# Kernel optimization log

Measured on AMD Instinct MI355X. Metric: run time of the kernel, lower is better.

Reference implementation:

```python
import jax, jax.numpy as jnp
from jax import lax

D_MODEL = 1024
BATCH = 4
SEQ = 4096
DEPTH = 1
DEC_BATCH = 128
DEC_SEQ = 8
PAST_LEN = 16384

LRU_WIDTH = D_MODEL
LRU_BLOCKS = 16
LRU_BLOCK = LRU_WIDTH // LRU_BLOCKS
CONV_WIDTH = 4
LRU_C = 8.0
N_HEADS = 16
N_KV_HEADS = 4
HEAD_DIM = 64
GROUP = N_HEADS // N_KV_HEADS
Q_WIDTH = N_HEADS * HEAD_DIM
KV_WIDTH = N_KV_HEADS * HEAD_DIM
WINDOW = 128
ATTN_BLOCK = 128
PEER_HEADS = 8
N_KEYS = 128
N_EXPERTS = N_KEYS * N_KEYS
KEY_DIM = 128
PEER_TOPK = 16
N_ACTIVE = PEER_HEADS * PEER_TOPK
PEER_CHUNK = 128
IN_SPLITS = (LRU_WIDTH, LRU_WIDTH, Q_WIDTH, KV_WIDTH, KV_WIDTH, D_MODEL, D_MODEL)
IN_COLS = LRU_WIDTH * 2 + Q_WIDTH + KV_WIDTH * 2 + D_MODEL * 2
EPS = 1e-6
NEG_INF = -1e30


def _rmsnorm(x, g):
    xf = x.astype(jnp.float32)
    y = xf * lax.rsqrt(jnp.mean(xf * xf, axis=-1, keepdims=True) + EPS)
    return (y * g.astype(jnp.float32)).astype(x.dtype)


def _split_in(z):
    parts, start = [], 0
    for w in IN_SPLITS:
        parts.append(z[..., start:start + w])
        start += w
    return parts


def _alibi_slopes():
    return 2.0 ** (-8.0 * jnp.arange(1, N_HEADS + 1, dtype=jnp.float32) / N_HEADS)


def _causal_conv(xr, buf, w, b):
    T = xr.shape[1]
    full = jnp.concatenate([buf.astype(xr.dtype), xr], axis=1)
    y = sum(full[:, j:j + T] * w[j] for j in range(CONV_WIDTH)) + b
    return y, full[:, -(CONV_WIDTH - 1):]


def _lin_combine(left, right):
    a1, b1 = left
    a2, b2 = right
    return a1 * a2, a2 * b1 + b2


def _rglru(xc, h0, w_a, b_a, w_x, b_x, lam):
    B, T, C = xc.shape
    xb = xc.reshape(B, T, LRU_BLOCKS, LRU_BLOCK)
    r = jax.nn.sigmoid((jnp.einsum('btnj,njk->btnk', xb, w_a).reshape(B, T, C) + b_a).astype(jnp.float32))
    i = jax.nn.sigmoid((jnp.einsum('btnj,njk->btnk', xb, w_x).reshape(B, T, C) + b_x).astype(jnp.float32))
    log_a = LRU_C * r * jax.nn.log_sigmoid(lam.astype(jnp.float32))
    a = jnp.exp(log_a)
    bterm = jnp.sqrt(-jnp.expm1(2.0 * log_a)) * (i * xc.astype(jnp.float32))
    bterm = bterm.at[:, 0].add(a[:, 0] * h0.astype(jnp.float32))
    _, h = lax.associative_scan(_lin_combine, (a, bterm), axis=1)
    return h, h[:, -1]


def _window_attend(q, k, v, qpos, kpos, sinks):
    B, L, Tq = q.shape[:3]
    s = jnp.einsum('blqkgd,blskd->blkgqs', q, k).astype(jnp.float32) * (HEAD_DIM ** -0.5)
    dist = qpos[:, :, None] - kpos[:, None, :]
    valid = (dist >= 0) & (dist <= WINDOW) & (kpos[:, None, :] >= 0)
    slopes = _alibi_slopes().reshape(N_KV_HEADS, GROUP)
    s = s - slopes[None, None, :, :, None, None] * dist.astype(jnp.float32)[None, :, None, None]
    s = jnp.where(valid[None, :, None, None], s, NEG_INF)
    sink = jnp.broadcast_to(sinks.astype(jnp.float32).reshape(1, 1, N_KV_HEADS, GROUP, 1, 1), s.shape[:-1] + (1,))
    p = jax.nn.softmax(jnp.concatenate([s, sink], axis=-1), axis=-1)[..., :-1]
    o = jnp.einsum('blkgqs,blskd->blqkgd', p.astype(v.dtype), v)
    return o.reshape(B, L * Tq, Q_WIDTH)


def _band(t):
    B, S = t.shape[:2]
    tb = t.reshape(B, S // ATTN_BLOCK, ATTN_BLOCK, N_KV_HEADS, HEAD_DIM)
    prev = jnp.concatenate([jnp.zeros_like(tb[:, :1]), tb[:, :-1]], axis=1)
    return jnp.concatenate([prev, tb], axis=2)


def _peer(xn, w_query, sub_keys, expert_u, expert_v):
    B, T, D = xn.shape
    n = B * T
    xt = xn.reshape(n, D)
    qr = (xt @ w_query).reshape(n, PEER_HEADS, 2, KEY_DIM)
    s = jnp.einsum('nhpd,hpkd->nhpk', qr, sub_keys).astype(jnp.float32)
    s_top, i_top = lax.top_k(s, PEER_TOPK)
    cand = (s_top[:, :, 0, :, None] + s_top[:, :, 1, None, :]).reshape(n, PEER_HEADS, PEER_TOPK * PEER_TOPK)
    cand_idx = (i_top[:, :, 0, :, None] * N_KEYS + i_top[:, :, 1, None, :]).reshape(n, PEER_HEADS, PEER_TOPK * PEER_TOPK)
    best, pos = lax.top_k(cand, PEER_TOPK)
    idx = jnp.take_along_axis(cand_idx, pos, axis=-1).reshape(n, N_ACTIVE)
    g = jax.nn.softmax(best, axis=-1).reshape(n, N_ACTIVE).astype(xt.dtype)
    pad = (-n) % PEER_CHUNK
    xt_p = jnp.pad(xt, ((0, pad), (0, 0))).reshape(-1, PEER_CHUNK, D)
    idx_p = jnp.pad(idx, ((0, pad), (0, 0))).reshape(-1, PEER_CHUNK, N_ACTIVE)
    g_p = jnp.pad(g, ((0, pad), (0, 0))).reshape(-1, PEER_CHUNK, N_ACTIVE)

    def expert_block(args):
        xc, ic, gc = args
        act = jax.nn.gelu(jnp.einsum('cd,ced->ce', xc, expert_u[ic])) * gc
        return jnp.einsum('ce,ced->cd', act, expert_v[ic])

    out = lax.map(expert_block, (xt_p, idx_p, g_p)).reshape(-1, D)[:n]
    return out.reshape(B, T, D)


def _layer(x, conv_buf, h0, k_past, v_past, norm1_g, w_in, conv_w, conv_b, rg_w_a, rg_b_a, rg_w_x, rg_b_x,
           rg_lambda, q_norm_g, k_norm_g, attn_sinks, w_branch_lru, w_branch_attn, w_out, norm2_g,
           peer_w_query, peer_sub_keys, expert_u, expert_v):
    B, T, _ = x.shape
    xn = _rmsnorm(x, norm1_g)
    xr, gr, q, k, v, ga, gb = _split_in(xn @ w_in)
    xc, new_conv = _causal_conv(xr, conv_buf, conv_w, conv_b)
    h, h_last = _rglru(xc, h0, rg_w_a, rg_b_a, rg_w_x, rg_b_x, rg_lambda)
    lru_out = h.astype(x.dtype) * jax.nn.gelu(gr)
    q = _rmsnorm(q.reshape(B, T, N_KV_HEADS, GROUP, HEAD_DIM), q_norm_g)
    k = _rmsnorm(k.reshape(B, T, N_KV_HEADS, HEAD_DIM), k_norm_g)
    v = v.reshape(B, T, N_KV_HEADS, HEAD_DIM)
    if k_past is None:
        nb = T // ATTN_BLOCK
        start = jnp.arange(nb)[:, None] * ATTN_BLOCK
        qpos = start + jnp.arange(ATTN_BLOCK)[None]
        kpos = start - ATTN_BLOCK + jnp.arange(2 * ATTN_BLOCK)[None]
        qb = q.reshape(B, nb, ATTN_BLOCK, N_KV_HEADS, GROUP, HEAD_DIM)
        attn = _window_attend(qb, _band(k), _band(v), qpos, kpos, attn_sinks)
        new_k, new_v = k[:, -WINDOW:], v[:, -WINDOW:]
    else:
        kk = jnp.concatenate([k_past.astype(k.dtype), k], axis=1)
        vv = jnp.concatenate([v_past.astype(v.dtype), v], axis=1)
        qpos = (PAST_LEN + jnp.arange(T))[None]
        kpos = (PAST_LEN - WINDOW + jnp.arange(WINDOW + T))[None]
        attn = _window_attend(q[:, None], kk[:, None], vv[:, None], qpos, kpos, attn_sinks)
        new_k, new_v = kk[:, -WINDOW:], vv[:, -WINDOW:]
    merged = jax.nn.sigmoid(ga) * (lru_out @ w_branch_lru) + jax.nn.sigmoid(gb) * (attn @ w_branch_attn)
    hres = x + merged @ w_out
    y = hres + _peer(_rmsnorm(hres, norm2_g), peer_w_query, peer_sub_keys, expert_u, expert_v)
    return y, new_conv, h_last, new_k, new_v


def setup_inputs(seed: int = 0) -> dict:
    key = jax.random.key(seed)
    ks = jax.random.split(key, 32)
    f32 = jnp.float32
    nrm = lambda k, shape, scale: jax.random.normal(k, shape, f32) * scale
    u = jax.random.uniform(ks[14], (DEPTH, LRU_WIDTH), f32, minval=0.9, maxval=0.999)
    sg = u ** (1.0 / LRU_C)
    lam = jnp.log(sg) - jnp.log1p(-sg)
    return {
        'x_prompt': nrm(ks[0], (BATCH, SEQ, D_MODEL), 1.0),
        'x_sample': nrm(ks[1], (DEC_BATCH, DEC_SEQ, D_MODEL), 1.0),
        'cache_conv': nrm(ks[2], (DEPTH, DEC_BATCH, CONV_WIDTH - 1, LRU_WIDTH), 1.0),
        'state_lru': nrm(ks[3], (DEPTH, DEC_BATCH, LRU_WIDTH), 0.5),
        'cache_k': nrm(ks[4], (DEPTH, DEC_BATCH, WINDOW, N_KV_HEADS, HEAD_DIM), 1.0),
        'cache_v': nrm(ks[5], (DEPTH, DEC_BATCH, WINDOW, N_KV_HEADS, HEAD_DIM), 1.0),
        'norm1_g': 1.0 + nrm(ks[6], (DEPTH, D_MODEL), 0.02),
        'w_in': nrm(ks[7], (DEPTH, D_MODEL, IN_COLS), D_MODEL ** -0.5),
        'conv_w': nrm(ks[8], (DEPTH, CONV_WIDTH, LRU_WIDTH), CONV_WIDTH ** -0.5),
        'conv_b': nrm(ks[9], (DEPTH, LRU_WIDTH), 0.01),
        'rg_w_a': nrm(ks[10], (DEPTH, LRU_BLOCKS, LRU_BLOCK, LRU_BLOCK), LRU_BLOCK ** -0.5),
        'rg_b_a': nrm(ks[11], (DEPTH, LRU_WIDTH), 0.01),
        'rg_w_x': nrm(ks[12], (DEPTH, LRU_BLOCKS, LRU_BLOCK, LRU_BLOCK), LRU_BLOCK ** -0.5),
        'rg_b_x': nrm(ks[13], (DEPTH, LRU_WIDTH), 0.01),
        'rg_lambda': lam,
        'q_norm_g': 1.0 + nrm(ks[15], (DEPTH, HEAD_DIM), 0.02),
        'k_norm_g': 1.0 + nrm(ks[16], (DEPTH, HEAD_DIM), 0.02),
        'attn_sinks': nrm(ks[17], (DEPTH, N_HEADS), 0.5),
        'w_branch_lru': nrm(ks[18], (DEPTH, LRU_WIDTH, D_MODEL), LRU_WIDTH ** -0.5),
        'w_branch_attn': nrm(ks[19], (DEPTH, Q_WIDTH, D_MODEL), Q_WIDTH ** -0.5),
        'w_out': nrm(ks[20], (DEPTH, D_MODEL, D_MODEL), D_MODEL ** -0.5),
        'norm2_g': 1.0 + nrm(ks[21], (DEPTH, D_MODEL), 0.02),
        'peer_w_query': nrm(ks[22], (DEPTH, D_MODEL, PEER_HEADS * 2 * KEY_DIM), D_MODEL ** -0.5),
        'peer_sub_keys': nrm(ks[23], (DEPTH, PEER_HEADS, 2, N_KEYS, KEY_DIM), KEY_DIM ** -0.5),
        'expert_u': nrm(ks[24], (DEPTH, N_EXPERTS, D_MODEL), D_MODEL ** -0.5),
        'expert_v': nrm(ks[25], (DEPTH, N_EXPERTS, D_MODEL), 0.1),
    }


def reference(x_prompt, x_sample, cache_conv, state_lru, cache_k, cache_v, norm1_g, w_in, conv_w, conv_b,
              rg_w_a, rg_b_a, rg_w_x, rg_b_x, rg_lambda, q_norm_g, k_norm_g, attn_sinks, w_branch_lru,
              w_branch_attn, w_out, norm2_g, peer_w_query, peer_sub_keys, expert_u, expert_v):
    yp, ys = x_prompt, x_sample
    conv_p, lru_p, k_p, v_p = [], [], [], []
    conv_s, lru_s, k_s, v_s = [], [], [], []
    for l in range(DEPTH):
        lp = (norm1_g[l], w_in[l], conv_w[l], conv_b[l], rg_w_a[l], rg_b_a[l], rg_w_x[l], rg_b_x[l],
              rg_lambda[l], q_norm_g[l], k_norm_g[l], attn_sinks[l], w_branch_lru[l], w_branch_attn[l],
              w_out[l], norm2_g[l], peer_w_query[l], peer_sub_keys[l], expert_u[l], expert_v[l])
        zero_buf = jnp.zeros((yp.shape[0], CONV_WIDTH - 1, LRU_WIDTH), yp.dtype)
        zero_h = jnp.zeros((yp.shape[0], LRU_WIDTH), jnp.float32)
        yp, c, h, kw, vw = _layer(yp, zero_buf, zero_h, None, None, *lp)
        conv_p.append(c); lru_p.append(h); k_p.append(kw); v_p.append(vw)
        ys, c, h, kw, vw = _layer(ys, cache_conv[l], state_lru[l], cache_k[l], cache_v[l], *lp)
        conv_s.append(c); lru_s.append(h); k_s.append(kw); v_s.append(vw)
    new_conv_p, new_lru_p = jnp.stack(conv_p), jnp.stack(lru_p)
    new_k_p, new_v_p = jnp.stack(k_p), jnp.stack(v_p)
    new_conv_s, new_lru_s = jnp.stack(conv_s), jnp.stack(lru_s)
    new_k_s, new_v_s = jnp.stack(k_s), jnp.stack(v_s)
    return (yp, ys, new_conv_p, new_lru_p, new_k_p, new_v_p, new_conv_s, new_lru_s, new_k_s, new_v_s)
```

## Files before the change

kernel.hip:

```cpp
#include <hip/hip_runtime.h>
#include <hip/hip_cooperative_groups.h>
#include <stdint.h>
#include <cstdio>
namespace cg = cooperative_groups;

typedef unsigned short u16;
typedef __attribute__((ext_vector_type(8))) short bf16x8;
typedef __attribute__((ext_vector_type(4))) float f32x4;

constexpr int D = 1024;
constexpr int NP = 16384;
constexpr int NTOK = 17408;
constexpr int SEQ = 4096;
constexpr int MT = 136;
constexpr float EPS = 1e-6f;

constexpr size_t O_Y = 0;
constexpr size_t O_CONVP = 17825792;
constexpr size_t O_LRUP = O_CONVP + 12288;
constexpr size_t O_KP = O_LRUP + 4096;
constexpr size_t O_VP = O_KP + 131072;
constexpr size_t O_CONVS = O_VP + 131072;
constexpr size_t O_LRUS = O_CONVS + 393216;
constexpr size_t O_KS = O_LRUS + 131072;
constexpr size_t O_VS = O_KS + 4194304;

constexpr size_t W_WTIN = 0;
constexpr size_t W_WTLRU = W_WTIN + (size_t)5632 * 1024 * 2;
constexpr size_t W_WTATTN = W_WTLRU + (size_t)1024 * 1024 * 2;
constexpr size_t W_WTOUT = W_WTATTN + (size_t)1024 * 1024 * 2;
constexpr size_t W_WTQ = W_WTOUT + (size_t)1024 * 1024 * 2;
constexpr size_t W_SK = W_WTQ + (size_t)2048 * 1024 * 2;
constexpr size_t W_RGA = W_SK + (size_t)16 * 128 * 128 * 2;
constexpr size_t W_RGX = W_RGA + (size_t)65536 * 2;
constexpr size_t W_EU = W_RGX + (size_t)65536 * 2;
constexpr size_t W_EV = W_EU + (size_t)16384 * 1024;
constexpr size_t W_ESC = W_EV + (size_t)16384 * 1024;
constexpr size_t W_XN = W_ESC + (size_t)32768 * 4;
constexpr size_t W_ZA = W_XN + (size_t)NTOK * 1024 * 2;
constexpr size_t W_ZB = W_ZA + (size_t)NTOK * 2048 * 2;
constexpr size_t W_AGG = W_ZB + (size_t)NTOK * 1536 * 2;
constexpr size_t W_SSQ = W_AGG + (size_t)128 * 1024 * 2 * 4;
constexpr size_t W_BAR = W_SSQ + (size_t)NTOK * 16 * 4;
constexpr size_t W_Q = W_BAR + (size_t)3456 * 4;
constexpr size_t W_ACT = W_Q + (size_t)8 * 256;
constexpr size_t W_END = W_ACT + (size_t)NTOK * 128 * 4;

constexpr int SMEM_BYTES = 81920;

struct Params {
  const float *x_prompt, *x_sample, *cache_conv, *state_lru, *cache_k, *cache_v, *norm1_g, *w_in, *conv_w,
      *conv_b, *rg_w_a, *rg_b_a, *rg_w_x, *rg_b_x, *rg_lambda, *q_norm_g, *k_norm_g, *attn_sinks,
      *w_branch_lru, *w_branch_attn, *w_out, *norm2_g, *peer_w_query, *peer_sub_keys, *expert_u, *expert_v;
  float* out;
  char* ws;
};

typedef const __attribute__((address_space(4))) Params KParams;
__device__ __forceinline__ KParams* fresh_params() {
  unsigned long long k = (unsigned long long)__builtin_amdgcn_kernarg_segment_ptr();
  asm volatile("" : "+s"(k));
  return (KParams*)k;
}
__device__ __forceinline__ u16 f2bf(float f) {
  uint32_t u = __float_as_uint(f);
  u += 0x7FFFu + ((u >> 16) & 1u);
  return (u16)(u >> 16);
}
__device__ __forceinline__ float bf2f(u16 h) { return __uint_as_float(((uint32_t)h) << 16); }
__device__ __forceinline__ uint32_t pack2(float a, float b) {
  uint32_t r;
  asm("v_cvt_pk_bf16_f32 %0, %1, %2" : "=v"(r) : "v"(a), "v"(b));
  return r;
}
__device__ __forceinline__ uint4 pack8(const float* v) {
  uint4 o;
  o.x = pack2(v[0], v[1]); o.y = pack2(v[2], v[3]); o.z = pack2(v[4], v[5]); o.w = pack2(v[6], v[7]);
  return o;
}
__device__ __forceinline__ void unpack8(uint4 u, float* v) {
  v[0] = __uint_as_float(u.x << 16); v[1] = __uint_as_float(u.x & 0xFFFF0000u);
  v[2] = __uint_as_float(u.y << 16); v[3] = __uint_as_float(u.y & 0xFFFF0000u);
  v[4] = __uint_as_float(u.z << 16); v[5] = __uint_as_float(u.z & 0xFFFF0000u);
  v[6] = __uint_as_float(u.w << 16); v[7] = __uint_as_float(u.w & 0xFFFF0000u);
}
__device__ __forceinline__ float sigmoidf_(float x) { return __builtin_amdgcn_rcpf(1.f + __expf(-x)); }
__device__ __forceinline__ float gelu_tanh(float x) {
  float y = 0.7978845608028654f * (x + 0.044715f * x * x * x);
  float t = 1.f - 2.f * __builtin_amdgcn_rcpf(__expf(2.f * y) + 1.f);
  return 0.5f * x * (1.f + t);
}
__device__ __forceinline__ uint32_t ordf(float f) {
  uint32_t u = __float_as_uint(f);
  return (u & 0x80000000u) ? ~u : (u | 0x80000000u);
}
__device__ __forceinline__ float unordf(uint32_t o) {
  uint32_t u = (o & 0x80000000u) ? (o ^ 0x80000000u) : ~o;
  return __uint_as_float(u);
}
__device__ __forceinline__ unsigned hw_xcc_id() { return (unsigned)__builtin_amdgcn_s_getreg((3 << 11) | 20) & 0xFu; }
__device__ __forceinline__ int opaque_tid() {
  int t = threadIdx.x;
  asm volatile("" : "+v"(t));
  return t;
}
__device__ __forceinline__ const float* xrow(KParams& p, int row) {
  return row < NP ? p.x_prompt + (size_t)row * D : p.x_sample + (size_t)(row - NP) * D;
}

#define INS16(T, V)                                  \
  {                                                  \
    uint32_t _v = (V);                               \
    _Pragma("unroll") for (int _q = 0; _q < 16; _q++) { \
      uint32_t _hi = max(T[_q], _v);                 \
      _v = min(T[_q], _v);                           \
      T[_q] = _hi;                                   \
    }                                                \
  }

#define CE_DESC(A_, B_) { const uint32_t _h = max(A_, B_), _l = min(A_, B_); A_ = _h; B_ = _l; }
__device__ __forceinline__ void sort16_desc(uint32_t (&t)[16]) {
#pragma unroll
  for (int k = 2; k <= 16; k <<= 1) {
#pragma unroll
    for (int j = k >> 1; j > 0; j >>= 1) {
#pragma unroll
      for (int i = 0; i < 16; i++) {
        const int l = i ^ j;
        if (l > i) {
          if ((i & k) == 0) { CE_DESC(t[i], t[l]); } else { CE_DESC(t[l], t[i]); }
        }
      }
    }
  }
}
__device__ __forceinline__ void merge16_desc(uint32_t (&T)[16], const uint32_t (&S)[16]) {
#pragma unroll
  for (int i = 0; i < 16; i++) T[i] = max(T[i], S[15 - i]);
#pragma unroll
  for (int j = 8; j > 0; j >>= 1) {
#pragma unroll
    for (int i = 0; i < 16; i++) {
      const int l = i ^ j;
      if (l > i) { CE_DESC(T[i], T[l]); }
    }
  }
}

__device__ __forceinline__ void transpose_cvt(const float* __restrict__ W, u16* __restrict__ Wt, int K, int N,
                                              size_t gtid, size_t gsz) {
  size_t total = (size_t)N * (K / 8);
  for (size_t c = gtid; c < total; c += gsz) {
    int n = (int)(c % N);
    int kg = (int)(c / N);
    float v[8];
#pragma unroll
    for (int i = 0; i < 8; i++) v[i] = W[(size_t)(kg * 8 + i) * N + n];
    *(uint4*)(Wt + (size_t)n * K + kg * 8) = pack8(v);
  }
}
__device__ __forceinline__ void plain_cvt(const float* __restrict__ S, u16* __restrict__ Dst, size_t n, size_t gtid,
                                          size_t gsz) {
  size_t total = n / 8;
  const float4* s4 = (const float4*)S;
  for (size_t c = gtid; c < total; c += gsz) {
    float4 a = s4[2 * c], b = s4[2 * c + 1];
    float v[8] = {a.x, a.y, a.z, a.w, b.x, b.y, b.z, b.w};
    *(uint4*)(Dst + c * 8) = pack8(v);
  }
}

__device__ __forceinline__ void phase0(KParams& p, char* smem) {
  const int tid = opaque_tid();
  const size_t gtid = (size_t)blockIdx.x * 256 + tid, gsz = (size_t)gridDim.x * 256;
  char* ws = p.ws;
  {
    const int lane = tid & 63;
    const int gw = (int)(gtid >> 6), nw = (int)(gsz >> 6);
    u16* XN = (u16*)(ws + W_XN);
    for (int row = gw; row < NTOK; row += nw) {
      const float4* xr = (const float4*)xrow(p, row);
      float4 v[4];
      float ss = 0.f;
#pragma unroll
      for (int i = 0; i < 4; i++) {
        v[i] = xr[lane + i * 64];
        ss += v[i].x * v[i].x + v[i].y * v[i].y + v[i].z * v[i].z + v[i].w * v[i].w;
      }
#pragma unroll
      for (int o = 32; o > 0; o >>= 1) ss += __shfl_xor(ss, o);
      float rstd = rsqrtf(ss * (1.f / 1024.f) + EPS);
      const float4* g4 = (const float4*)p.norm1_g;
#pragma unroll
      for (int i = 0; i < 4; i++) {
        float4 g = g4[lane + i * 64];
        uint2 o;
        o.x = pack2(v[i].x * rstd * g.x, v[i].y * rstd * g.y);
        o.y = pack2(v[i].z * rstd * g.z, v[i].w * rstd * g.w);
        *(uint2*)(XN + (size_t)row * D + (lane + i * 64) * 4) = o;
// ... 322 lines not shown
  const float sink = p.attn_sinks[hq];
  float qg[2][8];
#pragma unroll
  for (int ks = 0; ks < 2; ks++)
#pragma unroll
    for (int i = 0; i < 8; i++) qg[ks][i] = p.q_norm_g[ks * 32 + quad * 8 + i] * 0.125f;
  const int nsub = sample ? 1 : 4;
  for (int sb = 0; sb < nsub; sb++) {
    const int r0 = sb * 16;
    const int ws0 = r0 < 32 ? r0 : 32;
    bf16x8 qa[2];
    {
      const int qr = sample ? (l15 & 7) : (r0 + l15);
      const u16* src = ZB + (size_t)(rowbase + qr) * 1536 + hq * 64 + quad * 8;
      float q0[8], q1[8];
      unpack8(*(const uint4*)src, q0);
      unpack8(*(const uint4*)(src + 32), q1);
      float ss = 0.f;
#pragma unroll
      for (int i = 0; i < 8; i++) ss += q0[i] * q0[i] + q1[i] * q1[i];
      ss += __shfl_xor(ss, 16);
      ss += __shfl_xor(ss, 32);
      const float rstd = rsqrtf(ss * (1.f / 64.f) + EPS);
#pragma unroll
      for (int i = 0; i < 8; i++) { q0[i] *= rstd * qg[0][i]; q1[i] *= rstd * qg[1][i]; }
      uint4 u0 = pack8(q0), u1 = pack8(q1);
      qa[0] = __builtin_bit_cast(bf16x8, u0);
      qa[1] = __builtin_bit_cast(bf16x8, u1);
    }
    f32x4 s[10];
#pragma unroll
    for (int kt = 0; kt < 10; kt++) {
      const u16* kp = Ks + (ws0 + kt * 16 + l15) * KS_LD + quad * 8;
      bf16x8 b0 = *(const bf16x8*)kp, b1 = *(const bf16x8*)(kp + 32);
      f32x4 z = {0.f, 0.f, 0.f, 0.f};
      z = __builtin_amdgcn_mfma_f32_16x16x32_bf16(qa[0], b0, z, 0, 0, 0);
      s[kt] = __builtin_amdgcn_mfma_f32_16x16x32_bf16(qa[1], b1, z, 0, 0, 0);
    }
    float mx[4] = {-1e30f, -1e30f, -1e30f, -1e30f};
#pragma unroll
    for (int kt = 0; kt < 10; kt++) {
      const int jj = ws0 + kt * 16 + l15;
      const bool posok = sample ? (jj < 136) : (p0 - 128 + jj >= 0);
#pragma unroll
      for (int e = 0; e < 4; e++) {
        const int r = r0 + quad * 4 + e;
        const int dist = r + 128 - jj;
        const bool ok = posok && dist >= 0 && dist <= 128;
        float v = ok ? (s[kt][e] - slope * (float)dist) : -1e30f;
        s[kt][e] = v;
        mx[e] = fmaxf(mx[e], v);
      }
    }
    float sum[4];
#pragma unroll
    for (int e = 0; e < 4; e++) {
      float m = mx[e];
      m = fmaxf(m, __shfl_xor(m, 1));
      m = fmaxf(m, __shfl_xor(m, 2));
      m = fmaxf(m, __shfl_xor(m, 4));
      m = fmaxf(m, __shfl_xor(m, 8));
      m = fmaxf(m, sink);
      mx[e] = m;
      sum[e] = 0.f;
    }
#pragma unroll
    for (int kt = 0; kt < 10; kt++) {
#pragma unroll
      for (int e = 0; e < 4; e++) {
        float pv = __expf(s[kt][e] - mx[e]);
        sum[e] += pv;
        Ps[(quad * 4 + e) * PS_LD + kt * 16 + l15] = f2bf(pv);
      }
    }
#pragma unroll
    for (int e = 0; e < 4; e++) {
      float t = sum[e];
      t += __shfl_xor(t, 1);
      t += __shfl_xor(t, 2);
      t += __shfl_xor(t, 4);
      t += __shfl_xor(t, 8);
      sum[e] = 1.f / (t + __expf(sink - mx[e]));
    }
    __syncthreads();
    f32x4 o[4];
#pragma unroll
    for (int nt = 0; nt < 4; nt++) o[nt] = (f32x4){0.f, 0.f, 0.f, 0.f};
#pragma unroll
    for (int kk = 0; kk < 5; kk++) {
      bf16x8 pa = *(const bf16x8*)(Ps + l15 * PS_LD + kk * 32 + quad * 8);
#pragma unroll
      for (int nt = 0; nt < 4; nt++) {
        bf16x8 vb = *(const bf16x8*)(Vt + (nt * 16 + l15) * VT_LD + ws0 + kk * 32 + quad * 8);
        o[nt] = __builtin_amdgcn_mfma_f32_16x16x32_bf16(pa, vb, o[nt], 0, 0, 0);
      }
    }
#pragma unroll
    for (int e = 0; e < 4; e++) {
      const int r = quad * 4 + e;
      if (!sample || r < 8) {
        u16* dst = ATT + (size_t)(rowbase + r0 + r) * 1024 + hq * 64 + l15;
#pragma unroll
        for (int nt = 0; nt < 4; nt++) dst[nt * 16] = f2bf(o[nt][e] * sum[e]);
      }
    }
    __syncthreads();
  }
}

constexpr int XC_LD = 68;
__device__ __forceinline__ void lru_tile(KParams& p, char* smem, int mt, int nb, int mode) {
  const int tid = opaque_tid(), lane = tid & 63, w = tid >> 6, l15 = lane & 15, quad = lane >> 4;
  float* xcF = (float*)smem;
  float* aL = xcF + 128 * XC_LD;
  float* aggL = aL + 128 * XC_LD;
  const u16* ZA = (const u16*)(p.ws + W_ZA);
  const bool sample = mt >= 128;
  const int m0 = mt * 128;
  const int cb = nb * 64;
  __syncthreads();
  {
    const int ch = tid & 7;
    float cw[4][8], cbias[8];
#pragma unroll
    for (int j = 0; j < 4; j++)
#pragma unroll
      for (int i = 0; i < 8; i++) cw[j][i] = p.conv_w[j * 1024 + cb + ch * 8 + i];
#pragma unroll
    for (int i = 0; i < 8; i++) cbias[i] = p.conv_b[cb + ch * 8 + i];
#pragma unroll
    for (int it = 0; it < 4; it++) {
      const int r = (tid >> 3) + it * 32;
      const int grow = m0 + r;
      const int t = sample ? (r & 7) : ((mt & 31) * 128 + r);
      float y[8];
#pragma unroll
      for (int i = 0; i < 8; i++) y[i] = cbias[i];
#pragma unroll
      for (int d = 0; d < 4; d++) {
        float xv[8];
        if (t - d >= 0) {
          unpack8(*(const uint4*)(ZA + (size_t)(grow - d) * 2048 + cb + ch * 8), xv);
        } else if (sample) {
          const int bb = (m0 - NP + r) >> 3;
          const float* src = p.cache_conv + ((size_t)bb * 3 + (3 + t - d)) * 1024 + cb + ch * 8;
          float4 a = *(const float4*)src, b4 = *(const float4*)(src + 4);
          xv[0] = a.x; xv[1] = a.y; xv[2] = a.z; xv[3] = a.w; xv[4] = b4.x; xv[5] = b4.y; xv[6] = b4.z; xv[7] = b4.w;
        } else {
#pragma unroll
          for (int i = 0; i < 8; i++) xv[i] = 0.f;
        }
#pragma unroll
        for (int i = 0; i < 8; i++) y[i] += cw[3 - d][i] * xv[i];
        if (d == 0 && mode == 1) {
          if (!sample) {
            if ((mt & 31) == 31 && r >= 125) {
              float* dst = p.out + O_CONVP + ((size_t)(mt >> 5) * 3 + (r - 125)) * 1024 + cb + ch * 8;
              *(float4*)dst = make_float4(xv[0], xv[1], xv[2], xv[3]);
              *(float4*)(dst + 4) = make_float4(xv[4], xv[5], xv[6], xv[7]);
            }
          } else if (t >= 5) {
            const int bb = (m0 - NP + r) >> 3;
            float* dst = p.out + O_CONVS + ((size_t)bb * 3 + (t - 5)) * 1024 + cb + ch * 8;
            *(float4*)dst = make_float4(xv[0], xv[1], xv[2], xv[3]);
            *(float4*)(dst + 4) = make_float4(xv[4], xv[5], xv[6], xv[7]);
          }
        }
      }
      *(float4*)(xcF + r * XC_LD + ch * 8) = make_float4(y[0], y[1], y[2], y[3]);
      *(float4*)(xcF + r * XC_LD + ch * 8 + 4) = make_float4(y[4], y[5], y[6], y[7]);
    }
  }
  __syncthreads();
  {
    const u16* RA = (const u16*)(p.ws + W_RGA) + nb * 4096;
    const u16* RX = (const u16*)(p.ws + W_RGX) + nb * 4096;
    f32x4 aR[2][4], aI[2][4];
#pragma unroll
    for (int i = 0; i < 2; i++)
#pragma unroll
      for (int j = 0; j < 4; j++) { aR[i][j] = (f32x4){0.f, 0.f, 0.f, 0.f}; aI[i][j] = (f32x4){0.f, 0.f, 0.f, 0.f}; }
#pragma unroll
    for (int ks = 0; ks < 2; ks++) {
      bf16x8 a[2];
#pragma unroll
      for (int i = 0; i < 2; i++) {
        const float* src = xcF + (w * 32 + i * 16 + l15) * XC_LD + ks * 32 + quad * 8;
        float4 x0 = *(const float4*)src, x1 = *(const float4*)(src + 4);
        float v[8] = {x0.x, x0.y, x0.z, x0.w, x1.x, x1.y, x1.z, x1.w};
        uint4 u = pack8(v);
        a[i] = __builtin_bit_cast(bf16x8, u);
      }
#pragma unroll
      for (int j = 0; j < 4; j++) {
        bf16x8 ba = *(const bf16x8*)(RA + (j * 16 + l15) * 64 + ks * 32 + quad * 8);
        bf16x8 bx = *(const bf16x8*)(RX + (j * 16 + l15) * 64 + ks * 32 + quad * 8);
#pragma unroll
        for (int i = 0; i < 2; i++) {
          aR[i][j] = __builtin_amdgcn_mfma_f32_16x16x32_bf16(a[i], ba, aR[i][j], 0, 0, 0);
          aI[i][j] = __builtin_amdgcn_mfma_f32_16x16x32_bf16(a[i], bx, aI[i][j], 0, 0, 0);
        }
      }
    }
#pragma unroll
    for (int j = 0; j < 4; j++) {
      const int c = cb + j * 16 + l15;
      const float ba = p.rg_b_a[c], bx = p.rg_b_x[c];
      const float ls = -log1pf(__expf(-p.rg_lambda[c]));
#pragma unroll
      for (int i = 0; i < 2; i++)
#pragma unroll
        for (int e = 0; e < 4; e++) {
          const int row = w * 32 + i * 16 + quad * 4 + e;
          const float rg = sigmoidf_(aR[i][j][e] + ba);
          const float ig = sigmoidf_(aI[i][j][e] + bx);
          const float la = 8.f * rg * ls;
          const float av = __expf(la);
          const float x2 = 2.f * la;
          const float emt = -x2 * (1.f + x2 * (0.5f + x2 * (0.16666667f + x2 * (0.041666668f + x2 * 0.008333334f))));
          const float em = x2 > -0.25f ? emt : 1.f - __expf(x2);
          const float mult = __builtin_amdgcn_sqrtf(fmaxf(em, 0.f));
          const int idx = row * XC_LD + j * 16 + l15;
          const float xv = xcF[idx];
          aL[idx] = av;
          xcF[idx] = mult * ig * xv;
        }
    }
  }
  __syncthreads();
  const int c = cb + lane;
  float* carL = aggL + 512;
  if (!sample) {
    float* AGGP = (float*)(p.ws + W_AGG);
    float* AGGH = AGGP + 128 * 1024;
    const int chunk = mt & 31, base = mt - chunk;
    if (mode == 1) {
      float Pq[8], Hq[8];
#pragma unroll
      for (int k = 0; k < 8; k++) {
        const int q = w * 8 + k;
        const bool ok = q < chunk;
        Pq[k] = ok ? AGGP[(base + q) * 1024 + c] : 1.f;
        Hq[k] = ok ? AGGH[(base + q) * 1024 + c] : 0.f;
      }
      float Pc = 1.f, hc = 0.f;
#pragma unroll
      for (int k = 0; k < 8; k++) { hc = Pq[k] * hc + Hq[k]; Pc *= Pq[k]; }
      carL[(w * 64 + lane) * 2] = Pc;
      carL[(w * 64 + lane) * 2 + 1] = hc;
    }
    float P = 1.f, h = 0.f;
#pragma unroll 8
    for (int rr = 0; rr < 32; rr++) {
      const float av = aL[(w * 32 + rr) * XC_LD + lane], bv = xcF[(w * 32 + rr) * XC_LD + lane];
      h = av * h + bv;
      P *= av;
    }
    aggL[(w * 64 + lane) * 2] = P;
    aggL[(w * 64 + lane) * 2 + 1] = h;
    __syncthreads();
    if (mode == 0) {
      if (w == 0) {
        float Pt = 1.f, ht = 0.f;
#pragma unroll
        for (int q = 0; q < 4; q++) {
          const float Pq = aggL[(q * 64 + lane) * 2], hq = aggL[(q * 64 + lane) * 2 + 1];
          ht = Pq * ht + hq;
          Pt *= Pq;
        }
        AGGP[mt * 1024 + c] = Pt;
        AGGH[mt * 1024 + c] = ht;
      }
    } else {
      float hin = 0.f;
#pragma unroll
      for (int q = 0; q < 4; q++) hin = carL[(q * 64 + lane) * 2] * hin + carL[(q * 64 + lane) * 2 + 1];
      for (int q = 0; q < w; q++) hin = aggL[(q * 64 + lane) * 2] * hin + aggL[(q * 64 + lane) * 2 + 1];
      float hh = hin;
#pragma unroll 8
      for (int rr = 0; rr < 32; rr++) {
        const int row = w * 32 + rr;
        const float av = aL[row * XC_LD + lane], bv = xcF[row * XC_LD + lane];
        hh = av * hh + bv;
        xcF[row * XC_LD + lane] = hh;
      }
      if (chunk == 31 && w == 3) p.out[O_LRUP + (size_t)(mt >> 5) * 1024 + c] = hh;
    }
  } else {
    float hh = 0.f;
    float h0v[4];
#pragma unroll
    for (int k = 0; k < 4; k++) h0v[k] = p.state_lru[(size_t)(((m0 - NP + w * 32) >> 3) + k) * 1024 + c];
#pragma unroll
    for (int rr = 0; rr < 32; rr++) {
      const int row = w * 32 + rr;
      const int bb = (m0 - NP + row) >> 3;
      const int t = row & 7;
      if (t == 0) hh = h0v[rr >> 3];
      const float av = aL[row * XC_LD + lane], bv = xcF[row * XC_LD + lane];
      hh = av * hh + bv;
      xcF[row * XC_LD + lane] = hh;
      if (t == 7) p.out[O_LRUS + (size_t)bb * 1024 + c] = hh;
    }
  }
  if (mode == 1) {
    __syncthreads();
    u16* LO = (u16*)(p.ws + W_ZB);
    const int ch = tid & 7;
#pragma unroll
    for (int it = 0; it < 4; it++) {
      const int r = (tid >> 3) + it * 32;
      float g[8];
      unpack8(*(const uint4*)(ZA + (size_t)(m0 + r) * 2048 + 1024 + cb + ch * 8), g);
      const float4 h0 = *(const float4*)(xcF + r * XC_LD + ch * 8), h1 = *(const float4*)(xcF + r * XC_LD + ch * 8 + 4);
      float v[8] = {h0.x * gelu_tanh(g[0]), h0.y * gelu_tanh(g[1]), h0.z * gelu_tanh(g[2]), h0.w * gelu_tanh(g[3]),
                    h1.x * gelu_tanh(g[4]), h1.y * gelu_tanh(g[5]), h1.z * gelu_tanh(g[6]), h1.w * gelu_tanh(g[7])};
      *(uint4*)(LO + (size_t)(m0 + r) * 1024 + cb + ch * 8) = pack8(v);
    }
  }
}

template <int NW>
__device__ __forceinline__ void g3_tile(KParams& p, char* smem, int mt, int n0) {
  const int tid = opaque_tid();
  float* Cs = (float*)smem;
  const u16* LO = (const u16*)(p.ws + W_ZB);
  const u16* ATT = (const u16*)(p.ws + W_XN);
  const u16* WL = (const u16*)(p.ws + W_WTLRU);
  const u16* WA = (const u16*)(p.ws + W_WTATTN);
  const u16* ZC = (const u16*)p.out;
  u16* MG = (u16*)(p.ws + W_ZA);
  constexpr int TPR = NW / 8;
  constexpr int RPI = 256 / TPR;
  const int cc = (tid % TPR) * 8;
#pragma unroll
  for (int pass = 0; pass < 2; pass++) {
    f32x4 acc[4][NW / 32];
    zero_acc(acc);
    gemm_tile<NW>((pass ? ATT : LO) + (size_t)mt * 128 * 1024, 1024, (pass ? WA : WL) + (size_t)n0 * 1024, 1024, 1024, acc,
                  smem, tid);
    __syncthreads();
    acc_to_cs(acc, Cs, tid);
    __syncthreads();
#pragma unroll
    for (int i = 0; i < 128 / RPI; i++) {
      const int r = (tid / TPR) + RPI * i;
      const size_t row = (size_t)(mt * 128 + r);
      float4 a = *(const float4*)(Cs + r * CS_LD + cc), b = *(const float4*)(Cs + r * CS_LD + cc + 4);
      float v[8] = {a.x, a.y, a.z, a.w, b.x, b.y, b.z, b.w};
      float g[8];
      unpack8(*(const uint4*)(ZC + row * 2048 + pass * 1024 + n0 + cc), g);
      u16* mp = MG + row * 1024 + n0 + cc;
      if (pass == 0) {
#pragma unroll
        for (int q = 0; q < 8; q++) v[q] *= sigmoidf_(g[q]);
      } else {
        float pv[8];
        unpack8(*(const uint4*)mp, pv);
#pragma unroll
        for (int q = 0; q < 8; q++) v[q] = pv[q] + v[q] * sigmoidf_(g[q]);
      }
      *(uint4*)mp = pack8(v);
    }
    __syncthreads();
  }
}

__device__ __forceinline__ void phase_g3(KParams& p, char* smem, int vb) {
  for (int it = blockIdx.x; it < 1024 + 128; it += gridDim.x) {
    int mt, nt;
    if (it < 1024) {
      tile_map(it, MT * 8, 8, mt, nt, vb);
      g3_tile<128>(p, smem, mt, nt * 128);
    } else {
      tile_map(1024 + ((it - 1024) >> 1), MT * 8, 8, mt, nt, vb);
      g3_tile<64>(p, smem, mt, nt * 128 + ((it - 1024) & 1) * 64);
    }
  }
}

template <int NW>
__device__ __forceinline__ void g4_tile(KParams& p, char* smem, int mt, int n0) {
  const int tid = opaque_tid();
  float* Cs = (float*)smem;
  const u16* MG = (const u16*)(p.ws + W_ZA);
  const u16* WO = (const u16*)(p.ws + W_WTOUT);
  u16* HG = (u16*)(p.ws + W_ZB);
  float* SSQ = (float*)(p.ws + W_SSQ);
  constexpr int TPR = NW / 8;
  constexpr int RPI = 256 / TPR;
  f32x4 acc[4][NW / 32];
  zero_acc(acc);
  gemm_tile<NW>(MG + (size_t)mt * 128 * 1024, 1024, WO + (size_t)n0 * 1024, 1024, 1024, acc, smem, tid);
  __syncthreads();
  acc_to_cs(acc, Cs, tid);
  __syncthreads();
  const int cc = (tid % TPR) * 8;
  const float4 g0 = *(const float4*)(p.norm2_g + n0 + cc), g1 = *(const float4*)(p.norm2_g + n0 + cc + 4);
#pragma unroll
  for (int i = 0; i < 128 / RPI; i++) {
    const int r = (tid / TPR) + RPI * i;
    const int row = mt * 128 + r;
    float4 a = *(const float4*)(Cs + r * CS_LD + cc), b = *(const float4*)(Cs + r * CS_LD + cc + 4);
    const float* xr = xrow(p, row) + n0 + cc;
    float4 x0 = *(const float4*)xr, x1 = *(const float4*)(xr + 4);
    a.x += x0.x; a.y += x0.y; a.z += x0.z; a.w += x0.w;
    b.x += x1.x; b.y += x1.y; b.z += x1.z; b.w += x1.w;
    float* ho = p.out + O_Y + (size_t)row * 1024 + n0 + cc;
    *(float4*)ho = a;
    *(float4*)(ho + 4) = b;
    float v[8] = {a.x * g0.x, a.y * g0.y, a.z * g0.z, a.w * g0.w, b.x * g1.x, b.y * g1.y, b.z * g1.z, b.w * g1.w};
    *(uint4*)(HG + (size_t)row * 1024 + n0 + cc) = pack8(v);
    float ss = a.x * a.x + a.y * a.y + a.z * a.z + a.w * a.w + b.x * b.x + b.y * b.y + b.z * b.z + b.w * b.w;
    ss += __shfl_xor(ss, 1);
    ss += __shfl_xor(ss, 2);
    ss += __shfl_xor(ss, 4);
    if ((tid & 7) == 0) SSQ[(size_t)row * 16 + ((n0 + cc) >> 6)] = ss;
  }
  __syncthreads();
}

__device__ __forceinline__ void phase_g4(KParams& p, char* smem, int vb) {
  for (int it = blockIdx.x; it < 1024 + 128; it += gridDim.x) {
    int mt, nt;
    if (it < 1024) {
      tile_map(it, MT * 8, 8, mt, nt, vb);
      g4_tile<128>(p, smem, mt, nt * 128);
    } else {
      tile_map(1024 + ((it - 1024) >> 1), MT * 8, 8, mt, nt, vb);
      g4_tile<64>(p, smem, mt, nt * 128 + ((it - 1024) & 1) * 64);
    }
  }
}

__device__ __forceinline__ float row_rstd(const float* SSQ, int row) {
  const float4 a = *(const float4*)(SSQ + (size_t)row * 16), b = *(const float4*)(SSQ + (size_t)row * 16 + 4),
               c = *(const float4*)(SSQ + (size_t)row * 16 + 8), d = *(const float4*)(SSQ + (size_t)row * 16 + 12);
  const float ss = (((a.x + a.y) + (a.z + a.w)) + ((b.x + b.y) + (b.z + b.w))) +
                   (((c.x + c.y) + (c.z + c.w)) + ((d.x + d.y) + (d.z + d.w)));
  return rsqrtf(ss * (1.f / 1024.f) + EPS);
}

template <int NW>
__device__ __forceinline__ void g5_tile(KParams& p, char* smem, int mt, int n0) {
  const int tid = opaque_tid();
  float* Cs = (float*)smem;
  const u16* HG = (const u16*)(p.ws + W_ZB);
  const u16* WQ = (const u16*)(p.ws + W_WTQ);
  const float* SSQ = (const float*)(p.ws + W_SSQ);
  u16* QR = (u16*)(p.ws + W_ZA);
  constexpr int TPR = NW / 8;
  constexpr int RPI = 256 / TPR;
  f32x4 acc[4][NW / 32];
  zero_acc(acc);
  gemm_tile<NW>(HG + (size_t)mt * 128 * 1024, 1024, WQ + (size_t)n0 * 1024, 1024, 1024, acc, smem, tid);
  __syncthreads();
  acc_to_cs(acc, Cs, tid);
  __syncthreads();
  const int cc = (tid % TPR) * 8;
#pragma unroll
  for (int i = 0; i < 128 / RPI; i++) {
    const int r = (tid / TPR) + RPI * i;
    const int row = mt * 128 + r;
    const float rs = row_rstd(SSQ, row);
    float4 a = *(const float4*)(Cs + r * CS_LD + cc), b = *(const float4*)(Cs + r * CS_LD + cc + 4);
    float v[8] = {a.x * rs, a.y * rs, a.z * rs, a.w * rs, b.x * rs, b.y * rs, b.z * rs, b.w * rs};
    *(uint4*)(QR + (size_t)row * 2048 + n0 + cc) = pack8(v);
  }
  __syncthreads();
}

__device__ __forceinline__ void phase_g5(KParams& p, char* smem, int vb) {
  for (int it = blockIdx.x; it < 2048 + 256; it += gridDim.x) {
    int mt, nt;
    if (it < 2048) {
      tile_map(it, MT * 16, 16, mt, nt, vb);
      g5_tile<128>(p, smem, mt, nt * 128);
    } else {
      tile_map(2048 + ((it - 2048) >> 1), MT * 16, 16, mt, nt, vb);
// ... 227 lines not shown
      const int tok0 = (int)it * 8;
      const char* ib = IDXb + (size_t)tok0 * 512;
      const char* ab = ACTb + (size_t)tok0 * 512;
      char* yb = Yb + (size_t)tok0 * 4096 + sl * 512;
      int nidA = *(const int*)(ib + lane4), nidB = *(const int*)(ib + 256 + lane4);
      float nacA = *(const float*)(ab + lane4), nacB = *(const float*)(ab + 256 + lane4);
      float2 nyv = *(const float2*)(yb + yl);
#pragma unroll 1
      for (int t = 0; t < 8; t++) {
        const int idA = nidA, idB = nidB;
        const float acA = nacA, acB = nacB;
        const float2 yv = nyv;
        char* ybt = yb;
        if (t < 7) {
          ib += 512; ab += 512; yb += 4096;
          nidA = *(const int*)(ib + lane4); nidB = *(const int*)(ib + 256 + lane4);
          nacA = *(const float*)(ab + lane4); nacB = *(const float*)(ab + 256 + lane4);
          nyv = *(const float2*)(yb + yl);
        }
        float o[16];
#pragma unroll
        for (int q = 0; q < 16; q++) o[q] = 0.f;
#pragma unroll
        for (int hf = 0; hf < 2; hf++) {
          uint4 vr[8];
#pragma unroll
          for (int i = 0; i < 8; i++) {
            const uint32_t id = (uint32_t)__shfl(hf ? idB : idA, i * 8 + esub);
            vr[i] = *(const uint4*)(Vs + (id * 128u + vl));
          }
#pragma unroll
          for (int i = 0; i < 8; i++) {
            float vv[16];
            dec16(vr[i], vv);
            const float a = __shfl(hf ? acB : acA, i * 8 + esub);
#pragma unroll
            for (int q = 0; q < 16; q++) o[q] += a * vv[q];
          }
        }
        float r8[8], r4[4], r2[2];
#pragma unroll
        for (int q = 0; q < 8; q++) {
          const float keep = b3 ? o[q + 8] : o[q];
          const float send = b3 ? o[q] : o[q + 8];
          r8[q] = keep + __shfl_xor(send, 8);
        }
#pragma unroll
        for (int q = 0; q < 4; q++) {
          const float keep = b4 ? r8[q + 4] : r8[q];
          const float send = b4 ? r8[q] : r8[q + 4];
          r4[q] = keep + __shfl_xor(send, 16);
        }
#pragma unroll
        for (int q = 0; q < 2; q++) {
          const float keep = b5 ? r4[q + 2] : r4[q];
          const float send = b5 ? r4[q] : r4[q + 2];
          r2[q] = keep + __shfl_xor(send, 32);
        }
        float2 h = yv;
        h.x += r2[0];
        h.y += r2[1];
        *(float2*)(ybt + yl) = h;
      }
    }
  }
}

#define XB_TMO      128
#define XB_XCNT(j)  (256  + 64 * (j))
#define XB_XSUB(j)  (1280 + 64 * (j))
#define XB_XGEN(j)  (2304 + 64 * (j))
#define XB_TOP      3328
#define XB_TOPGEN   3392
#define XCD_BAR_WORDS 3456
#define XB_SPIN_CAP (1u << 18)
#define LAS __attribute__((address_space(3)))
__device__ __forceinline__ unsigned xb_ld(unsigned* p) { return __hip_atomic_load(p, __ATOMIC_RELAXED, __HIP_MEMORY_SCOPE_AGENT); }
__device__ __forceinline__ unsigned xb_add(unsigned* p, unsigned v) { return __hip_atomic_fetch_add(p, v, __ATOMIC_RELAXED, __HIP_MEMORY_SCOPE_AGENT); }
__device__ __forceinline__ unsigned xb_xcc_id() { return (unsigned)__builtin_amdgcn_s_getreg((3 << 11) | 20) & 0xFu; }
#define XB_SPIN(cond, bar) do { unsigned _sp = 0; while (cond) { __builtin_amdgcn_s_sleep(1); \
    if ((++_sp & 255u) == 0u) { if (xb_ld(&(bar)[XB_TMO])) break; if (_sp > XB_SPIN_CAP) { atomicAdd(&(bar)[XB_TMO], 1u); break; } } } } while (0)
struct XcdBarrier { unsigned* bar; unsigned x; volatile LAS unsigned* st; };
__device__ __forceinline__ XcdBarrier xcd_barrier_post(unsigned* bar, volatile LAS unsigned* st) {
  XcdBarrier b; b.bar = bar; b.x = xb_xcc_id(); b.st = st;
  if (threadIdx.x == 0) st[2] = xb_add(&bar[XB_XCNT(b.x)], 1u);
  return b;
}
__device__ __forceinline__ void xcd_barrier_complete(unsigned* bar, unsigned x, unsigned& nloc, unsigned& nx) {
  const unsigned G = gridDim.x * gridDim.y * gridDim.z;
  unsigned sum, cnt, mine, sp = 0u;
  for (;;) {
    sum = 0u; cnt = 0u; mine = 0u;
#pragma unroll
    for (unsigned j = 0; j < 16; ++j) { const unsigned c = xb_ld(&bar[XB_XCNT(j)]); sum += c; cnt += (c > 0u) ? 1u : 0u; mine = (j == x) ? c : mine; }
    if (sum == G) break;
    __builtin_amdgcn_s_sleep(1);
    if ((++sp & 255u) == 0u) { if (xb_ld(&bar[XB_TMO])) break; if (sp > XB_SPIN_CAP) { atomicAdd(&bar[XB_TMO], 1u); break; } }
  }
  nloc = mine > 0u ? mine : 1u; nx = cnt > 0u ? cnt : 1u;
}
__device__ __forceinline__ void xcd_barrier(const XcdBarrier& b) {
  asm volatile("s_waitcnt vmcnt(0)" ::: "memory");
  __syncthreads();
  if (threadIdx.x == 0) {
    unsigned* bar = b.bar;
    __builtin_amdgcn_s_waitcnt(0);
    unsigned nloc = b.st[0], nx = b.st[1];
    if (nloc == 0u) { xcd_barrier_complete(bar, b.x, nloc, nx); b.st[0] = nloc; b.st[1] = nx; }
    const unsigned old = xb_add(&bar[XB_XSUB(b.x)], 1u);
    const unsigned gen = old / nloc;
    if (old + 1u == (gen + 1u) * nloc) {
      __builtin_amdgcn_fence(__ATOMIC_RELEASE, "agent");
      asm volatile("s_waitcnt vmcnt(0)" ::: "memory");
      const unsigned og = xb_add(&bar[XB_TOP], 1u);
      const unsigned tg = og / nx;
      if (og + 1u == (tg + 1u) * nx) xb_add(&bar[XB_TOPGEN], 1u);
      else XB_SPIN(xb_ld(&bar[XB_TOPGEN]) == tg, bar);
      __builtin_amdgcn_fence(__ATOMIC_ACQUIRE, "agent");
      xb_add(&bar[XB_XGEN(b.x)], 1u);
      asm volatile("s_waitcnt vmcnt(0)" ::: "memory");
    } else {
      XB_SPIN(xb_ld(&bar[XB_XGEN(b.x)]) == gen, bar);
      __builtin_amdgcn_fence(__ATOMIC_ACQUIRE, "agent");
      asm volatile("s_waitcnt vmcnt(0)" ::: "memory");
    }
  }
  __syncthreads();
}

#ifndef REP_MASK
#define REP_MASK 0
#endif
#define REPS(k) for (int _rep = 0; _rep < (((REP_MASK) >> (k)) & 1) + 1; _rep++)
__global__ void __launch_bounds__(256, 2) fwd_megakernel(Params p_) {
  extern __shared__ __attribute__((aligned(16))) char smem[];
  cg::grid_group grid = cg::this_grid();
  if (p_.ws == nullptr) grid.sync();
  volatile LAS unsigned* xst = (volatile LAS unsigned*)(smem + SMEM_BYTES - 16);
  if (threadIdx.x == 0) { xst[0] = 0u; xst[1] = 0u; xst[2] = 0u; xst[3] = 0u; }
  __syncthreads();
  const XcdBarrier xb = xcd_barrier_post((unsigned*)(p_.ws + W_BAR), xst);
  REPS(0) { phase0(*fresh_params(), smem); xcd_barrier(xb); }
  if (threadIdx.x == 0) {
    unsigned* bar = (unsigned*)(p_.ws + W_BAR);
    const unsigned per = gridDim.x >> 3;
    bool uni = (gridDim.x & 7u) == 0u;
    for (unsigned j = 0; j < 16; ++j) { const unsigned cnt = xb_ld(&bar[XB_XCNT(j)]); if (cnt != (j < 8 ? per : 0u)) uni = false; }
    xst[3] = uni ? (xb.x * per + xst[2]) : blockIdx.x;
  }
  __syncthreads();
  const int vb = (int)xst[3];
  REPS(1) { phase_g1(*fresh_params(), smem, vb); xcd_barrier(xb); }
  REPS(2) {
    for (int it = blockIdx.x; it < 1536 + 2048; it += gridDim.x) {
      if (it < 1536) attn_item(*fresh_params(), smem, it);
      else { const int q = it - 1536; lru_tile(*fresh_params(), smem, q >> 4, q & 15, 0); }
    }
    xcd_barrier(xb);
  }
  REPS(3) {
    for (int it = blockIdx.x; it < MT * 16; it += gridDim.x) lru_tile(*fresh_params(), smem, it >> 4, it & 15, 1);
    xcd_barrier(xb);
  }
  REPS(4) { phase_g3(*fresh_params(), smem, vb); xcd_barrier(xb); }
  REPS(5) { phase_g4(*fresh_params(), smem, vb); xcd_barrier(xb); }
  REPS(6) { phase_g5(*fresh_params(), smem, vb); xcd_barrier(xb); }
  REPS(7) { phase_g6(*fresh_params(), smem, vb); xcd_barrier(xb); }
  phase7(*fresh_params());
  xcd_barrier(xb);
  phase7b(*fresh_params());
}

extern "C" void kernel_launch(void* const* d_in, const int* in_sizes, int n_in, void* d_out, int out_size, void* d_ws,
                              size_t ws_size, hipStream_t stream) {
  static int grid_blocks = 0;
  if (!grid_blocks) {
    int dev = 0, cus = 0, per_cu = 0;
    hipGetDevice(&dev);
    hipDeviceGetAttribute(&cus, hipDeviceAttributeMultiprocessorCount, dev);
    hipFuncSetAttribute((const void*)fwd_megakernel, hipFuncAttributeMaxDynamicSharedMemorySize, SMEM_BYTES);
    hipOccupancyMaxActiveBlocksPerMultiprocessor(&per_cu, fwd_megakernel, 256, SMEM_BYTES);
    if (per_cu < 1) per_cu = 1;
    grid_blocks = cus * per_cu;
  }
  Params p{};
  const float** pp = (const float**)&p;
  for (int i = 0; i < 26; i++) pp[i] = (const float*)d_in[i];
  p.out = (float*)d_out;
  p.ws = (char*)d_ws;
  (void)hipMemsetAsync((char*)d_ws + W_BAR, 0, (size_t)3456 * 4 + 8 * 256, stream);
  void* args[] = {&p};
  hipError_t e = hipLaunchCooperativeKernel((void*)fwd_megakernel, dim3(grid_blocks), dim3(256), args, SMEM_BYTES, stream);
  if (e != hipSuccess) fprintf(stderr, "cooperative launch failed: %s (grid %d)\n", hipGetErrorString(e), grid_blocks);
}
```

Baseline: 1.363 ms.

## Fuse LRU scan passes via per-tile flags instead of a grid barrier

The two-pass RG-LRU chunked scan, previously split across a grid-wide barrier, now runs in one phase. Each prompt tile publishes its chunk aggregate and sets a per-tile flag, and later tiles spin on their predecessors' flags before computing their carry-in. Attention work items are interleaved in the same phase. The LRU output moves to its own workspace buffer so it no longer aliases ZB while attention may still be using it. This removes one full grid barrier and a second pass over the tiles, at the cost of spin-waiting, which depends on in-order tile scheduling to avoid stalls, plus a bounded spin escape.

After: 1.293 ms. -5.1%, faster.

```diff
diff --git a/kernel.hip b/kernel.hip
--- a/kernel.hip
+++ b/kernel.hip
@@ -43,8 +43,10 @@
 constexpr size_t W_SSQ = W_AGG + (size_t)128 * 1024 * 2 * 4;
 constexpr size_t W_BAR = W_SSQ + (size_t)NTOK * 16 * 4;
 constexpr size_t W_Q = W_BAR + (size_t)3456 * 4;
-constexpr size_t W_ACT = W_Q + (size_t)8 * 256;
-constexpr size_t W_END = W_ACT + (size_t)NTOK * 128 * 4;
+constexpr size_t W_FLAG = W_Q + (size_t)8 * 256;
+constexpr size_t W_ACT = W_FLAG + (size_t)2048 * 4;
+constexpr size_t W_LO = W_ACT + (size_t)NTOK * 128 * 4;
+constexpr size_t W_END = W_LO + (size_t)NTOK * 1024 * 2;
 
 constexpr int SMEM_BYTES = 81920;
 
@@ -673,7 +675,7 @@
         }
 #pragma unroll
         for (int i = 0; i < 8; i++) y[i] += cw[3 - d][i] * xv[i];
-        if (d == 0 && mode == 1) {
+        if (d == 0 && mode != 0) {
           if (!sample) {
             if ((mt & 31) == 31 && r >= 125) {
               float* dst = p.out + O_CONVP + ((size_t)(mt >> 5) * 3 + (r - 125)) * 1024 + cb + ch * 8;
@@ -780,7 +782,7 @@
     aggL[(w * 64 + lane) * 2] = P;
     aggL[(w * 64 + lane) * 2 + 1] = h;
     __syncthreads();
-    if (mode == 0) {
+    if (mode == 0 || mode == 2) {
       if (w == 0) {
         float Pt = 1.f, ht = 0.f;
 #pragma unroll
@@ -789,9 +791,47 @@
           ht = Pq * ht + hq;
           Pt *= Pq;
         }
-        AGGP[mt * 1024 + c] = Pt;
-        AGGH[mt * 1024 + c] = ht;
-      }
+        if (mode == 0) {
+          AGGP[mt * 1024 + c] = Pt;
+          AGGH[mt * 1024 + c] = ht;
+        } else {
+          __hip_atomic_store(&AGGP[mt * 1024 + c], Pt, __ATOMIC_RELAXED, __HIP_MEMORY_SCOPE_AGENT);
+          __hip_atomic_store(&AGGH[mt * 1024 + c], ht, __ATOMIC_RELAXED, __HIP_MEMORY_SCOPE_AGENT);
+          asm volatile("s_waitcnt vmcnt(0)" ::: "memory");
+          if (lane == 0)
+            __hip_atomic_store((unsigned*)(p.ws + W_FLAG) + mt * 16 + nb, 1u, __ATOMIC_RELAXED, __HIP_MEMORY_SCOPE_AGENT);
+        }
+      }
+    }
+    if (mode == 2) {
+      {
+        const int q = w * 8 + (lane & 7);
+        const bool need = (lane < 8) && (q < chunk);
+        unsigned* fp = (unsigned*)(p.ws + W_FLAG) + (base + (need ? q : 0)) * 16 + nb;
+        unsigned spins = 0;
+        for (;;) {
+          const unsigned f = need ? __hip_atomic_load(fp, __ATOMIC_RELAXED, __HIP_MEMORY_SCOPE_AGENT) : 1u;
+          if (__ballot(f == 0u) == 0ull) break;
+          __builtin_amdgcn_s_sleep(2);
+          if (++spins > (1u << 20)) break;
+        }
+      }
+      float Pq[8], Hq[8];
+#pragma unroll
+      for (int k = 0; k < 8; k++) {
+        const int q = w * 8 + k;
+        const bool ok = q < chunk;
+        Pq[k] = ok ? __hip_atomic_load(&AGGP[(base + q) * 1024 + c], __ATOMIC_RELAXED, __HIP_MEMORY_SCOPE_AGENT) : 1.f;
+        Hq[k] = ok ? __hip_atomic_load(&AGGH[(base + q) * 1024 + c], __ATOMIC_RELAXED, __HIP_MEMORY_SCOPE_AGENT) : 0.f;
+      }
+      float Pc = 1.f, hc = 0.f;
+#pragma unroll
+      for (int k = 0; k < 8; k++) { hc = Pq[k] * hc + Hq[k]; Pc *= Pq[k]; }
+      carL[(w * 64 + lane) * 2] = Pc;
+      carL[(w * 64 + lane) * 2 + 1] = hc;
+      __syncthreads();
+    }
+    if (mode == 0) {
     } else {
       float hin = 0.f;
 #pragma unroll
@@ -824,9 +864,9 @@
       if (t == 7) p.out[O_LRUS + (size_t)bb * 1024 + c] = hh;
     }
   }
-  if (mode == 1) {
+  if (mode != 0) {
     __syncthreads();
-    u16* LO = (u16*)(p.ws + W_ZB);
+    u16* LO = (u16*)(p.ws + W_LO);
     const int ch = tid & 7;
 #pragma unroll
     for (int it = 0; it < 4; it++) {
@@ -845,7 +885,7 @@
 __device__ __forceinline__ void g3_tile(KParams& p, char* smem, int mt, int n0) {
   const int tid = opaque_tid();
   float* Cs = (float*)smem;
-  const u16* LO = (const u16*)(p.ws + W_ZB);
+  const u16* LO = (const u16*)(p.ws + W_LO);
   const u16* ATT = (const u16*)(p.ws + W_XN);
   const u16* WL = (const u16*)(p.ws + W_WTLRU);
   const u16* WA = (const u16*)(p.ws + W_WTATTN);
@@ -1379,14 +1419,10 @@
   const int vb = (int)xst[3];
   REPS(1) { phase_g1(*fresh_params(), smem, vb); xcd_barrier(xb); }
   REPS(2) {
-    for (int it = blockIdx.x; it < 1536 + 2048; it += gridDim.x) {
-      if (it < 1536) attn_item(*fresh_params(), smem, it);
-      else { const int q = it - 1536; lru_tile(*fresh_params(), smem, q >> 4, q & 15, 0); }
-    }
-    xcd_barrier(xb);
-  }
-  REPS(3) {
-    for (int it = blockIdx.x; it < MT * 16; it += gridDim.x) lru_tile(*fresh_params(), smem, it >> 4, it & 15, 1);
+    for (int it = blockIdx.x; it < MT * 16 + 1536; it += gridDim.x) {
+      if (it < MT * 16) { const int mt = it >> 4; lru_tile(*fresh_params(), smem, mt, it & 15, mt < 128 ? 2 : 1); }
+      else attn_item(*fresh_params(), smem, it - MT * 16);
+    }
     xcd_barrier(xb);
   }
   REPS(4) { phase_g3(*fresh_params(), smem, vb); xcd_barrier(xb); }
@@ -1415,7 +1451,7 @@
   for (int i = 0; i < 26; i++) pp[i] = (const float*)d_in[i];
   p.out = (float*)d_out;
   p.ws = (char*)d_ws;
-  (void)hipMemsetAsync((char*)d_ws + W_BAR, 0, (size_t)3456 * 4 + 8 * 256, stream);
+  (void)hipMemsetAsync((char*)d_ws + W_BAR, 0, (size_t)3456 * 4 + 8 * 256 + 2048 * 4, stream);
   void* args[] = {&p};
   hipError_t e = hipLaunchCooperativeKernel((void*)fwd_megakernel, dim3(grid_blocks), dim3(256), args, SMEM_BYTES, stream);
   if (e != hipSuccess) fprintf(stderr, "cooperative launch failed: %s (grid %d)\n", hipGetErrorString(e), grid_blocks);
```
